# Performance work log

Measured on AMD Instinct MI355X. Metric: run time of the kernel, lower is better.

The kernel has to match this reference:

```python
"""Four-layer hybrid bidirectional encoder trunk.

Layer pattern (DEPTH=4): [A+B] -> [C] -> [A+B] -> [C], each token-mixer sub-layer
followed by a ConvFFN channel mixer.
  A: windowed grouped-query attention (|t-s|<=128) with per-head sink logit, banded blocks.
  B: LongNet-style dilated sliding-window attention, head groups (w,d) in
     {(128,1),(512,4),(2048,16)}, keys gathered by stride, group outputs merged by
     softmax-denominator weights.
  C: differential attention (two softmax maps, learned lambda, per-head RMSNorm).
All softmax heads use ALiBi (-m_h*|t-s|). Every sub-layer: sandwich RMSNorm with
adaLN shift/scale (pre) and gate (post) from the conditioning vector c.

Inputs: x (BATCH, SEQ, D_MODEL), c (BATCH, D_MODEL) + stacked per-layer parameters.
Output: (BATCH, SEQ, D_MODEL).
"""
import math
import jax
import jax.numpy as jnp
from jax import lax

D_MODEL = 2048
BATCH = 2
SEQ = 4096
DEPTH = 4

HEAD_DIM = 128
N_MIX_HEADS = D_MODEL // HEAD_DIM
A_Q_HEADS = N_MIX_HEADS // 4
A_KV_HEADS = max(1, A_Q_HEADS // 2)
A_GROUP = A_Q_HEADS // A_KV_HEADS
A_RADIUS = 128
B_PAIRS = ((128, 1), (512, 4), (2048, 16))
B_N_GROUPS = len(B_PAIRS)
B_HEADS_PER_GROUP = (N_MIX_HEADS - A_Q_HEADS) // B_N_GROUPS
B_KV_HEADS = B_HEADS_PER_GROUP
AB_IN_WIDTH = HEAD_DIM * (A_Q_HEADS + 2 * A_KV_HEADS + B_N_GROUPS * B_HEADS_PER_GROUP + 2 * B_KV_HEADS)
AB_OUT_WIDTH = HEAD_DIM * (A_Q_HEADS + B_HEADS_PER_GROUP)
C_HEADS = D_MODEL // (2 * HEAD_DIM)
C_IN_WIDTH = 3 * D_MODEL
D_FF = (D_MODEL * 43 // 16 + 127) // 128 * 128
CONV_WIDTH = 3
QBLOCK = 128
EPS = 1e-6
NEG_INF = -1e30
N_EVEN = (DEPTH + 1) // 2
N_ODD = DEPTH // 2


def rms_norm(x, g):
    xf = x.astype(jnp.float32)
    y = xf * lax.rsqrt(jnp.mean(xf * xf, axis=-1, keepdims=True) + EPS)
    return (y * g.astype(jnp.float32)).astype(x.dtype)


def alibi_slopes(n):
    return 2.0 ** (-8.0 * jnp.arange(1, n + 1, dtype=jnp.float32) / n)


def banded_attention(q, k, v, radius, slopes, step, sink=None):
    """Bidirectional band attention |i-j|<=radius in blocks of `radius` queries.
    q: (Z, L, Hk, G, Dh); k, v: (Z, L, Hk, Dh); slopes/sink: (Hk, G).
    ALiBi distance = step*|i-j|. Returns out (Z, L, Hk, G, Dh), log-denominator (Z, L, Hk, G)."""
    z, length, hk, g, dh = q.shape
    nb = -(-length // radius)
    pad = nb * radius - length
    qb = jnp.pad(q, ((0, 0), (0, pad), (0, 0), (0, 0), (0, 0))).reshape(z, nb, radius, hk, g, dh)
    kv_pad = ((0, 0), (radius, radius + pad), (0, 0), (0, 0))

    def windows(t):
        tb = jnp.pad(t, kv_pad).reshape(z, nb + 2, radius, hk, dh)
        return jnp.concatenate([tb[:, :-2], tb[:, 1:-1], tb[:, 2:]], axis=2)

    kw, vw = windows(k), windows(v)
    s = jnp.einsum('znqhgd,znkhd->znhgqk', qb, kw).astype(jnp.float32) * (dh ** -0.5)
    qpos = jnp.arange(nb * radius).reshape(nb, radius)
    kpos = jnp.arange(nb)[:, None] * radius - radius + jnp.arange(3 * radius)[None, :]
    dist = jnp.abs(kpos[:, None, :] - qpos[:, :, None])
    valid = (dist <= radius) & (kpos >= 0)[:, None, :] & (kpos < length)[:, None, :]
    bias = -(slopes.astype(jnp.float32)[None, :, :, None, None]
             * (step * dist).astype(jnp.float32)[:, None, None])
    s = jnp.where(valid[:, None, None], s + bias, NEG_INF)
    m = s.max(axis=-1)
    if sink is not None:
        sk = sink.astype(jnp.float32)[None, None, :, :, None]
        m = jnp.maximum(m, sk)
    p = jnp.exp(s - m[..., None])
    den = p.sum(axis=-1)
    if sink is not None:
        den = den + jnp.exp(sk - m)
    o = jnp.einsum('znhgqk,znkhd->znqhgd', p.astype(v.dtype), vw).astype(jnp.float32)
    den_t = jnp.transpose(den, (0, 1, 4, 2, 3))
    lse_t = jnp.transpose(m + jnp.log(den), (0, 1, 4, 2, 3))
    o = (o / den_t[..., None]).reshape(z, nb * radius, hk, g, dh)[:, :length]
    lse = lse_t.reshape(z, nb * radius, hk, g)[:, :length]
    return o.astype(q.dtype), lse


def fold_stride(t, d):
    b, s = t.shape[0], t.shape[1]
    rest = t.shape[2:]
    t = jnp.moveaxis(t.reshape((b, s // d, d) + rest), 2, 1)
    return t.reshape((b * d, s // d) + rest)


def unfold_stride(t, d, b):
    l = t.shape[1]
    rest = t.shape[2:]
    t = jnp.moveaxis(t.reshape((b, d, l) + rest), 1, 2)
    return t.reshape((b, l * d) + rest)


def local_dilated_mixer(h, w_in, w_out, sink):
    """Mixers A and B as parallel head groups of one combined projection."""
    b, s, _ = h.shape
    proj = h @ w_in
    sizes = [A_Q_HEADS * HEAD_DIM, A_KV_HEADS * HEAD_DIM, A_KV_HEADS * HEAD_DIM,
             B_N_GROUPS * B_HEADS_PER_GROUP * HEAD_DIM, B_KV_HEADS * HEAD_DIM, B_KV_HEADS * HEAD_DIM]
    idx = [sum(sizes[:i + 1]) for i in range(len(sizes) - 1)]
    qa, ka, va, qb, kb, vb = jnp.split(proj, idx, axis=-1)
    slopes = alibi_slopes(N_MIX_HEADS)

    qa = qa.reshape(b, s, A_KV_HEADS, A_GROUP, HEAD_DIM)
    ka = ka.reshape(b, s, A_KV_HEADS, HEAD_DIM)
    va = va.reshape(b, s, A_KV_HEADS, HEAD_DIM)
    oa, _ = banded_attention(qa, ka, va, A_RADIUS, slopes[:A_Q_HEADS].reshape(A_KV_HEADS, A_GROUP), 1,
                             sink=sink.reshape(A_KV_HEADS, A_GROUP))
    oa = oa.reshape(b, s, A_Q_HEADS * HEAD_DIM)

    qb = qb.reshape(b, s, B_N_GROUPS, B_HEADS_PER_GROUP, HEAD_DIM)
    kb = kb.reshape(b, s, B_KV_HEADS, HEAD_DIM)
    vb = vb.reshape(b, s, B_KV_HEADS, HEAD_DIM)
    outs, lses = [], []
    for gi, (window, dil) in enumerate(B_PAIRS):
        radius = window // (2 * dil)
        start = A_Q_HEADS + gi * B_HEADS_PER_GROUP
        sl = slopes[start:start + B_HEADS_PER_GROUP][:, None]
        o, lse = banded_attention(fold_stride(qb[:, :, gi], dil)[:, :, :, None, :],
                                  fold_stride(kb, dil), fold_stride(vb, dil), radius, sl, dil)
        outs.append(unfold_stride(o[:, :, :, 0], dil, b))
        lses.append(unfold_stride(lse[..., 0], dil, b))
    wts = jax.nn.softmax(jnp.stack(lses, axis=0), axis=0)
    ob = jnp.sum(wts[..., None] * jnp.stack(outs, axis=0).astype(jnp.float32), axis=0)
    ob = ob.astype(h.dtype).reshape(b, s, B_HEADS_PER_GROUP * HEAD_DIM)
    return jnp.concatenate([oa, ob], axis=-1) @ w_out


def diff_attention(h, w_in, w_out, lam_params, subln_g, lambda_init):
    """Mixer C: dense bidirectional differential attention, swept in query blocks."""
    b, s, _ = h.shape
    q, k, v = jnp.split(h @ w_in, 3, axis=-1)
    q = q.reshape(b, s, C_HEADS, 2, HEAD_DIM)
    k = k.reshape(b, s, C_HEADS, 2, HEAD_DIM)
    v = v.reshape(b, s, C_HEADS, 2 * HEAD_DIM)
    lp = lam_params.astype(jnp.float32)
    lam = jnp.exp(jnp.sum(lp[0] * lp[1])) - jnp.exp(jnp.sum(lp[2] * lp[3])) + lambda_init
    slopes = alibi_slopes(C_HEADS)
    nb = s // QBLOCK
    qblocks = jnp.moveaxis(q.reshape(b, nb, QBLOCK, C_HEADS, 2, HEAD_DIM), 1, 0)
    kpos = jnp.arange(s)
    scale = HEAD_DIM ** -0.5

    def block(args):
        qblk, start = args
        sc = jnp.einsum('bqhjd,bkhjd->bhjqk', qblk, k).astype(jnp.float32) * scale
        qpos = start + jnp.arange(QBLOCK)
        dist = jnp.abs(qpos[:, None] - kpos[None, :]).astype(jnp.float32)
        sc = sc - slopes[None, :, None, None, None] * dist
        a = jax.nn.softmax(sc, axis=-1)
        attn = a[:, :, 0] - lam * a[:, :, 1]
        return jnp.einsum('bhqk,bkhe->bqhe', attn.astype(v.dtype), v)

    o = lax.map(block, (qblocks, jnp.arange(nb) * QBLOCK))
    o = jnp.moveaxis(o, 0, 1).reshape(b, s, C_HEADS, 2 * HEAD_DIM)
    o = rms_norm(o, subln_g) * (1.0 - lambda_init)
    return o.reshape(b, s, D_MODEL) @ w_out


def conv_ffn(h, w_up, conv_w, conv_b, w_down):
    """Gated MLP with centred depthwise conv (width 3) on the activated branch."""
    gate, up = jnp.split(h @ w_up, 2, axis=-1)
    gp = jnp.pad(gate, ((0, 0), (1, 1), (0, 0)))
    gate = gp[:, :-2] * conv_w[0] + gp[:, 1:-1] * conv_w[1] + gp[:, 2:] * conv_w[2] + conv_b
    return (jax.nn.gelu(gate, approximate=True) * up) @ w_down


def setup_inputs(seed: int = 0) -> dict:
    key = jax.random.key(seed)
    ks = jax.random.split(key, 16)

    def nrm(k, shape, scale):
        return jax.random.normal(k, shape, jnp.float32) * scale

    return {
        "x": nrm(ks[0], (BATCH, SEQ, D_MODEL), 1.0),
        "c": nrm(ks[1], (BATCH, D_MODEL), 1.0),
        "ada_w": nrm(ks[2], (DEPTH, D_MODEL, 6 * D_MODEL), D_MODEL ** -0.5),
        "ada_b": nrm(ks[3], (DEPTH, 6 * D_MODEL), 0.02),
        "norm_g": 1.0 + nrm(ks[4], (DEPTH, 4, D_MODEL), 0.02),
        "ab_w_in": nrm(ks[5], (N_EVEN, D_MODEL, AB_IN_WIDTH), D_MODEL ** -0.5),
        "ab_w_out": nrm(ks[6], (N_EVEN, AB_OUT_WIDTH, D_MODEL), AB_OUT_WIDTH ** -0.5),
        "a_sink": nrm(ks[7], (N_EVEN, A_Q_HEADS), 0.5),
        "c_w_in": nrm(ks[8], (N_ODD, D_MODEL, C_IN_WIDTH), D_MODEL ** -0.5),
        "c_w_out": nrm(ks[9], (N_ODD, D_MODEL, D_MODEL), D_MODEL ** -0.5),
        "c_lambda": nrm(ks[10], (N_ODD, 4, HEAD_DIM), 0.1),
        "c_subln_g": 1.0 + nrm(ks[11], (N_ODD, 2 * HEAD_DIM), 0.02),
        "ffn_w_up": nrm(ks[12], (DEPTH, D_MODEL, 2 * D_FF), D_MODEL ** -0.5),
        "ffn_conv_w": nrm(ks[13], (DEPTH, CONV_WIDTH, D_FF), CONV_WIDTH ** -0.5),
        "ffn_conv_b": nrm(ks[14], (DEPTH, D_FF), 0.02),
        "ffn_w_down": nrm(ks[15], (DEPTH, D_FF, D_MODEL), D_FF ** -0.5),
    }


def reference(x, c, ada_w, ada_b, norm_g, ab_w_in, ab_w_out, a_sink, c_w_in, c_w_out,
              c_lambda, c_subln_g, ffn_w_up, ffn_conv_w, ffn_conv_b, ffn_w_down):
    cond = jax.nn.silu(c)
    for layer in range(DEPTH):
        mod = cond @ ada_w[layer] + ada_b[layer]
        sh1, sc1, g1, sh2, sc2, g2 = [m[:, None, :] for m in jnp.split(mod, 6, axis=-1)]
        h = rms_norm(x, norm_g[layer, 0]) * (1.0 + sc1) + sh1
        j = layer // 2
        if layer % 2 == 0:
            y = local_dilated_mixer(h, ab_w_in[j], ab_w_out[j], a_sink[j])
        else:
            lambda_init = 0.8 - 0.6 * math.exp(-0.3 * layer)
            y = diff_attention(h, c_w_in[j], c_w_out[j], c_lambda[j], c_subln_g[j], lambda_init)
        x = x + g1 * rms_norm(y, norm_g[layer, 1])
        h = rms_norm(x, norm_g[layer, 2]) * (1.0 + sc2) + sh2
        y = conv_ffn(h, ffn_w_up[layer], ffn_conv_w[layer], ffn_conv_b[layer], ffn_w_down[layer])
        x = x + g2 * rms_norm(y, norm_g[layer, 3])
    return x
```

## Files before the change

kernel.hip:

```cpp
#include <hip/hip_runtime.h>
#include <cstdio>
#include <cstdint>
namespace pg8 {
#define PG8_LAS __attribute__((address_space(3)))
typedef unsigned short bf16_t;
typedef short bf16x8 __attribute__((ext_vector_type(8)));
typedef float f32x4 __attribute__((ext_vector_type(4)));
typedef unsigned u32x4 __attribute__((ext_vector_type(4)));
constexpr int BM = 256, BK = 64, HALF = 128, HTB = HALF * BK * 2  , STAGE_BYTES = 8 * HTB, NXCD = 8, WGM = 8;

__host__ __device__ __forceinline__ int lds_byte(int r, int c) { const int st = (r >> 4) * 2 + (c >> 5), rr = r & 15, cc = c & 31, ob = rr * 64 + cc * 2; return st * 1024 + (ob ^ (((ob >> 9) & 1) << 5)); }
__host__ __device__ __forceinline__ void stage_rc(int b, int& R, int& C) { const int st = b / 1024, sb = b % 1024, swz = sb ^ (((sb >> 9) & 1) << 5); R = (st >> 1) * 16 + swz / 64; C = (st & 1) * 32 + (swz % 64) / 2; }
__host__ __device__ __forceinline__ int perm32(int rho) { const int n = rho >> 4, i = rho & 15; return 8 * (i >> 2) + 4 * n + (i & 3); }

struct Unit { int pm, pn; };
struct Gemm { const bf16_t* A; const bf16_t* Bt; int M, N, K; };

struct StaticOrder {
    int nM, nN, nwg, G, c;
    __host__ __device__ void init(int M, int N, int G_, int c_) { nM = M / BM; nN = N / BM; nwg = nM * nN; G = G_; c = c_; }
    __host__ __device__ bool next(int i, Unit& u) const {
        const long L = (long)i * G + c; if (L >= nwg) return false;
        int wgid = (int)L; { const int q = nwg / NXCD, r = nwg % NXCD, xcd = wgid % NXCD, off = wgid / NXCD; wgid = (xcd < r ? xcd * (q + 1) : r * (q + 1) + (xcd - r) * q) + off; }
        const int nig = WGM * nN, gid = wgid / nig, fm = gid * WGM, gsz = (nM - fm) < WGM ? (nM - fm) : WGM;
// ... 64 lines not shown
template <int CTRL> __device__ __forceinline__ float dpp_upd(float old, float x) { return __builtin_bit_cast(float, __builtin_amdgcn_update_dpp(__builtin_bit_cast(int, old), __builtin_bit_cast(int, x), CTRL, 0xf, 0xf, false)); }
__device__ __forceinline__ float gelu_tanh_mul(float v, float up) {
    const float e = __builtin_amdgcn_exp2f(v * fmaf(v * v, -0.10294324f, -2.3022082f));
    return v * up * __builtin_amdgcn_rcpf(1.f + e);
}
struct EpiAct {
    static constexpr bool PERM = true, AFTER_DRAIN = false;
    bf16_t* ACT; int dff; const float* cw; const float* cb; float* HG; float* HU; PG8_LAS float* bnd;
    __device__ __forceinline__ void operator()(const f32x4 (&acc)[2][2][4][2], const Unit& u, int wr, int wc, int fr, int fq) const {
        const int chl = wc * 32 + 8 * fq, ch = u.pn * 128 + chl;
        if (fr == 0) {
#pragma unroll
            for (int ai = 0; ai < 2; ++ai) { PG8_LAS float* p = bnd + ((2 * ai + wr) * 2 + 0) * 128 + chl; *(PG8_LAS f32x4*)p = acc[ai][0][0][0]; *(PG8_LAS f32x4*)(p + 4) = acc[ai][0][0][1]; } }
        if (fr == 15) {
#pragma unroll
            for (int ai = 0; ai < 2; ++ai) { PG8_LAS float* p = bnd + ((2 * ai + wr) * 2 + 1) * 128 + chl; *(PG8_LAS f32x4*)p = acc[ai][0][3][0]; *(PG8_LAS f32x4*)(p + 4) = acc[ai][0][3][1]; } }
        if (wr == 0 && fr <= 1) { float* p = HG + ((size_t)u.pm * 4 + fr) * dff + ch; *(f32x4*)p = acc[0][0][0][0]; *(f32x4*)(p + 4) = acc[0][0][0][1];
            if (fr == 0) { float* q = HU + ((size_t)u.pm * 2 + 0) * dff + ch; *(f32x4*)q = acc[0][1][0][0]; *(f32x4*)(q + 4) = acc[0][1][0][1]; } }
        if (wr == 1 && fr >= 14) { float* p = HG + ((size_t)u.pm * 4 + 2 + (fr - 14)) * dff + ch; *(f32x4*)p = acc[1][0][3][0]; *(f32x4*)(p + 4) = acc[1][0][3][1];
            if (fr == 15) { float* q = HU + ((size_t)u.pm * 2 + 1) * dff + ch; *(f32x4*)q = acc[1][1][3][0]; *(f32x4*)(q + 4) = acc[1][1][3][1]; } }
        f32x4 w0[2], w1[2], w2[2], bb[2];
#pragma unroll
        for (int n = 0; n < 2; ++n) { w0[n] = *(const f32x4*)(cw + ch + 4 * n); w1[n] = *(const f32x4*)(cw + dff + ch + 4 * n); w2[n] = *(const f32x4*)(cw + 2 * dff + ch + 4 * n); bb[n] = *(const f32x4*)(cb + ch + 4 * n); }
        asm volatile("s_waitcnt lgkmcnt(0)" ::: "memory"); __builtin_amdgcn_s_barrier(); asm volatile("" ::: "memory");
        f32x4 bp[2][2], bn[2][2];
#pragma unroll
        for (int ai = 0; ai < 2; ++ai) { const int c = 2 * ai + wr;
#pragma unroll
            for (int n = 0; n < 2; ++n) {
                bp[ai][n] = c > 0 ? *(const PG8_LAS f32x4*)(bnd + ((c - 1) * 2 + 1) * 128 + chl + 4 * n) : (f32x4){0.f, 0.f, 0.f, 0.f};
                bn[ai][n] = c < 3 ? *(const PG8_LAS f32x4*)(bnd + ((c + 1) * 2 + 0) * 128 + chl + 4 * n) : (f32x4){0.f, 0.f, 0.f, 0.f}; } }
        const int row0 = u.pm * BM + wr * 64 + fr;
#pragma unroll
        for (int ai = 0; ai < 2; ++ai)
#pragma unroll
            for (int m = 0; m < 4; ++m) {
                unsigned pk[4];
#pragma unroll
                for (int n = 0; n < 2; ++n) { float r[4];
#pragma unroll
                    for (int i = 0; i < 4; ++i) {
                        const float g = acc[ai][0][m][n][i];
                        const float oldp = (m == 0) ? bp[ai][n][i] : dpp_mov<0x121>(acc[ai][0][m == 0 ? 0 : m - 1][n][i]);
                        const float gp = dpp_upd<0x111>(oldp, g);
                        const float oldn = (m == 3) ? bn[ai][n][i] : dpp_mov<0x12F>(acc[ai][0][m == 3 ? 3 : m + 1][n][i]);
                        const float gn = dpp_upd<0x101>(oldn, g);
                        const float a = fmaf(w0[n][i], gp, fmaf(w1[n][i], g, fmaf(w2[n][i], gn, bb[n][i])));
                        r[i] = gelu_tanh_mul(a, acc[ai][1][m][n][i]);
                    }
                    pk[2 * n] = cvt_pk_bf16(r[0], r[1]); pk[2 * n + 1] = cvt_pk_bf16(r[2], r[3]); }
                u32x4 w; w.x = pk[0]; w.y = pk[1]; w.z = pk[2]; w.w = pk[3];
                *(u32x4*)(ACT + (size_t)(row0 + ai * HALF + m * 16) * dff + ch) = w;
            }
    }
};
template <class Epi, class Sched, bool ALIGN_EPI = false, bool SP2 = false>
__device__ __forceinline__ void gemm_phase(PG8_LAS unsigned char* lds, const Gemm g, const Sched& S, const Epi& E) {
    int tid_ = threadIdx.x; asm volatile("" : "+v"(tid_));
    const int tid = tid_, wid = __builtin_amdgcn_readfirstlane(tid >> 6), lane = tid & 63, wr = wid >> 2, wc = wid & 3, fr = lane & 15, fq = lane >> 4;
    const int K = g.K, nt = K / BK;
    unsigned voffA[2], voffB[2];
#pragma unroll
    for (int i = 0; i < 2; ++i) { int R, C; stage_rc(tid * 16 + i * 8192, R, C); const int Rb = Epi::PERM ? ((R & ~31) + perm32(R & 31)) : R;
        voffA[i] = (unsigned)(R * K + C) * 2u; voffB[i] = (unsigned)(Rb * K + C) * 2u; }
    const size_t kstep = (size_t)(BK * 2);
    const size_t hstep = (size_t)HALF * K * 2;
    const size_t tstep = 2 * hstep;
    const unsigned ldsw = (unsigned)wid * 1024u;
    const int aoff = lds_byte(wr * 64 + fr, fq * 8), boff = lds_byte(wc * 32 + fr, fq * 8);
#define PG8_SA(b, h) (((b) * 2 + (h)) * HTB)
#define PG8_SB(b, h) ((4 + (b) * 2 + (h)) * HTB)
#define PG8_STAGE(bufoff, gbase, voff) do { _Pragma("unroll") for (int _i = 0; _i < 2; ++_i) \
        __builtin_amdgcn_global_load_lds((const unsigned*)((const char*)(gbase) + (voff)[_i]), (PG8_LAS unsigned*)(lds + (bufoff) + ldsw + _i * 8192), 16, 0, 0); } while (0)
#define PG8_LDA(dst, b, h) do { _Pragma("unroll") for (int m = 0; m < 4; ++m) _Pragma("unroll") for (int k = 0; k < 2; ++k) dst[m][k] = *(const PG8_LAS bf16x8*)(lds + PG8_SA(b, h) + aoff + m * 2048 + k * 1024); } while (0)
#define PG8_LDB(dst, b, h) do { _Pragma("unroll") for (int n = 0; n < 2; ++n) _Pragma("unroll") for (int k = 0; k < 2; ++k) dst[n][k] = *(const PG8_LAS bf16x8*)(lds + PG8_SB(b, h) + boff + n * 2048 + k * 1024); } while (0)
#define PG8_MMA(ai, bj, At, Bt) do { __builtin_amdgcn_s_setprio(1); _Pragma("unroll") for (int m = 0; m < 4; ++m) _Pragma("unroll") for (int n = 0; n < 2; ++n) _Pragma("unroll") for (int k = 0; k < 2; ++k) \
        acc[ai][bj][m][n] = __builtin_amdgcn_mfma_f32_16x16x32_bf16(Bt[n][k], At[m][k], acc[ai][bj][m][n], 0, 0, 0); __builtin_amdgcn_s_setprio(0); } while (0)
#define PG8_WAIT_V(n) asm volatile("s_waitcnt vmcnt(" #n ")" ::: "memory")
#define PG8_WAIT_L(n) asm volatile("s_waitcnt lgkmcnt(" #n ")" ::: "memory")
#define PG8_BAR __builtin_amdgcn_s_barrier()
#define PG8_SCHED __builtin_amdgcn_sched_barrier(0)
    Unit cur, nxt; int ui = 0;
    if (!S.next(0, cur)) return;
    f32x4 acc[2][2][4][2];
#pragma unroll
    for (int a = 0; a < 2; ++a)
#pragma unroll
        for (int b = 0; b < 2; ++b)
#pragma unroll
            for (int m = 0; m < 4; ++m)
#pragma unroll
                for (int n = 0; n < 2; ++n) acc[a][b][m][n] = (f32x4){0.f, 0.f, 0.f, 0.f};
    bf16x8 At[4][2], B0[2][2], B1[2][2];
    const char* cA = (const char*)g.A + (size_t)cur.pm * tstep; const char* cB = (const char*)g.Bt + (size_t)cur.pn * tstep;
    S.a_ready(cur);
    if constexpr (SP2) {
        PG8_STAGE(PG8_SB(0, 0), cB, voffB); PG8_STAGE(PG8_SB(0, 1), cB + hstep, voffB); PG8_STAGE(PG8_SA(0, 0), cA, voffA); PG8_STAGE(PG8_SA(0, 1), cA + hstep, voffA);
        if (wr == 1) PG8_BAR;
        PG8_WAIT_V(2); PG8_BAR;
        PG8_STAGE(PG8_SB(1, 0), cB + kstep, voffB); PG8_STAGE(PG8_SA(1, 0), cA + kstep, voffA); PG8_STAGE(PG8_SB(1, 1), cB + hstep + kstep, voffB);
        PG8_WAIT_V(6); PG8_BAR;
    } else {
        PG8_STAGE(PG8_SB(0, 0), cB, voffB); PG8_STAGE(PG8_SA(0, 0), cA, voffA); PG8_STAGE(PG8_SB(0, 1), cB + hstep, voffB); PG8_STAGE(PG8_SA(0, 1), cA + hstep, voffA);
        if (wr == 1) PG8_BAR;
        PG8_WAIT_V(4); PG8_BAR;
        PG8_STAGE(PG8_SB(1, 0), cB + kstep, voffB); PG8_STAGE(PG8_SA(1, 0), cA + kstep, voffA); PG8_STAGE(PG8_SB(1, 1), cB + hstep + kstep, voffB);
// ... 474 lines not shown
      if ((t) >= 1) {                                                                                                                             \
        const int sp_ = ((TP) ^ 1) * 4 + pr; const char* ps_ = lds + PU_PS + sp_ * 4096 + lane * 16;                                              \
        const bf16x8 pa0 = *(const bf16x8*)(ps_), pa1 = *(const bf16x8*)(ps_ + 1024), pa2 = *(const bf16x8*)(ps_ + 2048), pa3 = *(const bf16x8*)(ps_ + 3072); \
        if (__builtin_amdgcn_readfirstlane(__float_as_int(FL[sp_])) != 0) {                                                                       \
          _Pragma("unroll") for (int r = 0; r < 16; ++r) { const float al_ = AL[sp_ * 32 + crow(r, hi)];                                          \
            _Pragma("unroll") for (int d = 0; d < 8; ++d) o[d][r] *= al_; } }                                                                     \
        pv_pipe(o, vb0 + ((TP) ^ 1) * 32768, pa0, pa1, pa2, pa3);                                                                                 \
        pv_pipe(o + 4, vb0 + ((TP) ^ 1) * 32768 + 16384, pa0, pa1, pa2, pa3);                                                                     \
      }                                                                                                                                           \
      SBAR(); if ((t) < NT) PWRITEV(TP); SYNC_ONLY(); } while (0)
    for (int t = 0; t <= NT; t += 2) { VSTEP(t, 0); if (t + 1 <= NT) VSTEP(t + 1, 1); }
#undef VSTEP
    asm volatile("s_waitcnt lgkmcnt(0)" ::: "memory"); __syncthreads();
    float rli[16];
#pragma unroll
    for (int r = 0; r < 16; ++r) rli[r] = __builtin_amdgcn_rcpf(LL[pr * 32 + crow(r, hi)]);
    ATT_GAS float* Ow = a.O + (long)(pr * QBLK) * a.ldo;
#pragma unroll
    for (int r = 0; r < 16; ++r) { const int orow = crow(r, hi);
#pragma unroll
      for (int d0 = 0; d0 < 8; ++d0) Ow[(long)orow * a.ldo + d0 * 32 + r32] = o[d0][r] * rli[r]; }
  }
  __syncthreads();
#undef PLOADK
#undef PLOADV
#undef PWRITEK
#undef PWRITEV
#undef SYNC_ONLY
}
#undef KSWZ
#undef SBAR
}
constexpr int DM = 2048, BATCH = 2, SEQ = 4096, DEPTH = 4, M = BATCH * SEQ;
constexpr int AB_IN = 3584, AB_OUT = 1024, C_IN = 6144, DFF = 5504, UPW = 2 * DFF, MODW = 6 * DM;
constexpr float EPS = 1e-6f;
constexpr int NWAVES = 8;
constexpr size_t MiB = 1u << 20;
constexpr size_t WS_CTL = 0, CTL_ZERO_BYTES = 2 * MiB;
constexpr size_t WS_MOD = 2 * MiB;
constexpr size_t WS_PART = 3 * MiB;
constexpr size_t WS_NRM = 12 * MiB;
constexpr size_t WS_WABIN = 16 * MiB;
constexpr size_t WS_WABOUT = 44 * MiB;
constexpr size_t WS_WCIN = 52 * MiB;
constexpr size_t WS_WCOUT = 100 * MiB;
constexpr size_t WS_WUP = 116 * MiB;
constexpr size_t WS_WDOWN = 288 * MiB;
constexpr size_t WS_H = 376 * MiB;
constexpr size_t WS_PROJ = 408 * MiB;
constexpr size_t WS_ATT = 504 * MiB;
constexpr size_t WS_LSE = WS_ATT + 64 * MiB;
constexpr size_t WS_O = 632 * MiB;
constexpr size_t WS_Y = 664 * MiB;
constexpr size_t WS_HG = 728 * MiB;
constexpr size_t WS_HU = 732 * MiB;
constexpr size_t WS_ACT = 900 * MiB;
constexpr size_t WS_END = 986 * MiB;
static_assert(WS_PART + (size_t)DEPTH * 16 * BATCH * MODW * 4 <= WS_WABIN, "ws map");
static_assert(WS_WABIN + (size_t)2 * AB_IN * DM * 2 <= WS_WABOUT && WS_WABOUT + (size_t)2 * DM * AB_OUT * 2 <= WS_WCIN, "ws map");
static_assert(WS_WCIN + (size_t)2 * C_IN * DM * 2 <= WS_WCOUT && WS_WCOUT + (size_t)2 * DM * DM * 2 <= WS_WUP, "ws map");
static_assert(WS_WUP + (size_t)4 * UPW * DM * 2 <= WS_WDOWN && WS_WDOWN + (size_t)4 * DM * DFF * 2 <= WS_H, "ws map");
static_assert(WS_H + (size_t)M * DM * 2 <= WS_PROJ && WS_PROJ + (size_t)M * C_IN * 2 <= WS_ATT && WS_ATT + (size_t)2 * M * DM * 4 <= WS_O, "ws map");
static_assert(WS_ATT + (size_t)3 * M * 512 * 4 <= WS_LSE && WS_LSE + (size_t)3 * M * 4 * 4 <= WS_O, "ws map");
static_assert(WS_O + (size_t)M * DM * 2 <= WS_Y && WS_Y + (size_t)M * DM * 4 <= WS_HG && WS_HG + (size_t)(M / 256) * 4 * DFF * 4 <= WS_HU && WS_HU + (size_t)(M / 256) * 2 * DFF * 4 <= WS_ACT && WS_ACT + (size_t)M * DFF * 2 <= WS_END, "ws map");
constexpr int CW_BAR = 4096;
constexpr int RING_OFF = 0, RING_BYTES = 131072;
constexpr int LDSCTL_OFF = RING_BYTES, MISC_OFF = LDSCTL_OFF + 320, BND_OFF = LDSCTL_OFF + 1024;
constexpr int LDS_BYTES = 147456;
static_assert(att::SHM_ATTN <= RING_BYTES && att::PU_LDS <= RING_BYTES, "attention LDS fits the ring region");

#define GAS __attribute__((address_space(1)))
#define LAS __attribute__((address_space(3)))
typedef unsigned short bf16;
typedef unsigned v4u __attribute__((ext_vector_type(4)));
typedef unsigned v2u __attribute__((ext_vector_type(2)));
typedef float f32x4 __attribute__((ext_vector_type(4)));
typedef GAS unsigned gu32;
#define LDS_WAIT() asm volatile("s_waitcnt lgkmcnt(0)" ::: "memory")
__device__ __forceinline__ unsigned pk2(float lo, float hi) { unsigned r; asm volatile("v_cvt_pk_bf16_f32 %0, %1, %2" : "=v"(r) : "v"(lo), "v"(hi)); return r; }
__device__ __forceinline__ float bf_lo(unsigned w) { return __uint_as_float(w << 16); }
__device__ __forceinline__ float bf_hi(unsigned w) { return __uint_as_float(w & 0xffff0000u); }
#define XB_TMO      128
#define XB_XCNT(j)  (256  + 64 * (j))
#define XB_XSUB(j)  (1280 + 64 * (j))
#define XB_XGEN(j)  (2304 + 64 * (j))
#define XB_TOP      3328
#define XB_TOPGEN   3392
#define XCD_BAR_WORDS 3456
#define XB_SPIN_CAP (1u << 18)

__device__ __forceinline__ unsigned xb_ld(unsigned* p)              { return __hip_atomic_load(p, __ATOMIC_RELAXED, __HIP_MEMORY_SCOPE_AGENT); }
__device__ __forceinline__ unsigned xb_add(unsigned* p, unsigned v) { return __hip_atomic_fetch_add(p, v, __ATOMIC_RELAXED, __HIP_MEMORY_SCOPE_AGENT); }
__device__ __forceinline__ unsigned xb_xcc_id() { return (unsigned)__builtin_amdgcn_s_getreg((3 << 11) | 20) & 0xFu; }
#define XB_SPIN(cond, bar) do { unsigned _sp = 0; while (cond) { __builtin_amdgcn_s_sleep(1); \
    if ((++_sp & 255u) == 0u) { if (xb_ld(&(bar)[XB_TMO])) break; if (_sp > XB_SPIN_CAP) { atomicAdd(&(bar)[XB_TMO], 1u); break; } } } } while (0)

struct XcdBarrier {
    unsigned* bar; unsigned x;
    volatile LAS unsigned* st;
};

__device__ __forceinline__ XcdBarrier xcd_barrier_post(unsigned* bar, volatile LAS unsigned* st) {
    XcdBarrier b; b.bar = bar; b.x = xb_xcc_id(); b.st = st;
    if (threadIdx.x == 0) (void)xb_add(&bar[XB_XCNT(b.x)], 1u);
    return b;
}
__device__ __forceinline__ void xcd_barrier_complete(unsigned* bar, unsigned x, unsigned& nloc, unsigned& nx) {
    const unsigned G = gridDim.x * gridDim.y * gridDim.z;
    unsigned sum, cnt, mine, sp = 0u;
    for (;;) {
        sum = 0u; cnt = 0u; mine = 0u;
#pragma unroll
        for (unsigned j = 0; j < 16; ++j) { const unsigned c = xb_ld(&bar[XB_XCNT(j)]); sum += c; cnt += (c > 0u) ? 1u : 0u; mine = (j == x) ? c : mine; }
        if (sum == G) break;
        __builtin_amdgcn_s_sleep(1);
        if ((++sp & 255u) == 0u) { if (xb_ld(&bar[XB_TMO])) break; if (sp > XB_SPIN_CAP) { atomicAdd(&bar[XB_TMO], 1u); break; } }
    }
    nloc = mine > 0u ? mine : 1u; nx = cnt > 0u ? cnt : 1u;
}

__device__ __forceinline__ void xcd_barrier(const XcdBarrier& b) {
    asm volatile("s_waitcnt vmcnt(0)" ::: "memory");
    __syncthreads();
    if (threadIdx.x == 0) {
        unsigned* bar = b.bar;
        __builtin_amdgcn_s_waitcnt(0);
        unsigned nloc = b.st[0], nx = b.st[1];
        if (nloc == 0u) { xcd_barrier_complete(bar, b.x, nloc, nx); b.st[0] = nloc; b.st[1] = nx; }
        const unsigned old = xb_add(&bar[XB_XSUB(b.x)], 1u);
        const unsigned gen = old / nloc;
        if (old + 1u == (gen + 1u) * nloc) {
            __builtin_amdgcn_fence(__ATOMIC_RELEASE, "agent");
            asm volatile("s_waitcnt vmcnt(0)" ::: "memory");
            const unsigned og = xb_add(&bar[XB_TOP], 1u);
            const unsigned tg = og / nx;
            if (og + 1u == (tg + 1u) * nx) xb_add(&bar[XB_TOPGEN], 1u);
            else XB_SPIN(xb_ld(&bar[XB_TOPGEN]) == tg, bar);
            __builtin_amdgcn_fence(__ATOMIC_ACQUIRE, "agent");
            xb_add(&bar[XB_XGEN(b.x)], 1u);
            asm volatile("s_waitcnt vmcnt(0)" ::: "memory");
        } else {
            XB_SPIN(xb_ld(&bar[XB_XGEN(b.x)]) == gen, bar);
            __builtin_amdgcn_fence(__ATOMIC_ACQUIRE, "agent");
            asm volatile("s_waitcnt vmcnt(0)" ::: "memory");
        }
    }
    __syncthreads();
}
struct Frame {
    LAS unsigned char* lds; char* ldsg;
    int tid, lane, wave, G, gw, NGW;
    const float *x, *c, *ada_w, *ada_b, *norm_g, *ab_w_in, *ab_w_out, *a_sink, *c_w_in, *c_w_out, *c_lambda, *c_subln_g, *w_up, *conv_w, *conv_b, *w_down;
    float* out; unsigned char* ws;
};
#define PHASE_IDS() int tid = threadIdx.x; asm volatile("" : "+v"(tid)); const int lane = tid & 63, wave = __builtin_amdgcn_readfirstlane(tid >> 6), gw = (int)blockIdx.x * NWAVES + wave; (void)lane; (void)gw
__device__ __forceinline__ float wave_sum(float v) {
#pragma unroll
    for (int o = 1; o < 64; o <<= 1) v += __shfl_xor(v, o);
    return v;
}
__device__ __forceinline__ void transpose_item(const float* W, int K, int N, bf16* WT, LAS float* scr, int item, int lane, int remap = 0) {
    const int nblk = N / 32, kb = item / nblk, nb = item % nblk, k0 = 64 * kb, n0 = 32 * nb;
    int d0 = n0; if (remap) { const int isup = n0 >= DFF, c0 = n0 - isup * DFF; d0 = (c0 >> 7) * 256 + isup * 128 + (c0 & 127); }
#pragma unroll 8
    for (int i = 0; i < 32; ++i) { const int kk = 2 * i + (lane >> 5); scr[kk * 33 + (lane & 31)] = W[(size_t)(k0 + kk) * N + n0 + (lane & 31)]; }
    LDS_WAIT(); asm volatile("" ::: "memory");
    const int c = lane & 7;
#pragma unroll
    for (int j = 0; j < 4; ++j) { const int n = (lane >> 3) + 8 * j; const LAS float* s = scr + (8 * c) * 33 + n;
        v4u o; o.x = pk2(s[0 * 33], s[1 * 33]); o.y = pk2(s[2 * 33], s[3 * 33]); o.z = pk2(s[4 * 33], s[5 * 33]); o.w = pk2(s[6 * 33], s[7 * 33]);
        *(GAS v4u*)(WT + (size_t)(d0 + n) * K + k0 + 8 * c) = o; }
    LDS_WAIT(); asm volatile("" ::: "memory");
}
__device__ __forceinline__ float silu_f(float v) { return v / (1.f + __expf(-v)); }

__device__ __forceinline__ void p0a_prologue(Frame& F) {
    PHASE_IDS();
    LAS float* scr = (LAS float*)(F.lds + RING_OFF + wave * 16384);
    constexpr int I_ABIN = (DM / 64) * (AB_IN / 32), I_ABOUT = (AB_OUT / 64) * (DM / 32), I_CIN = (DM / 64) * (C_IN / 32), I_COUT = (DM / 64) * (DM / 32),
                  I_UP = (DM / 64) * (UPW / 32), I_DOWN = (DFF / 64) * (DM / 32);
    constexpr int NT_ITEMS = 2 * I_ABIN + 2 * I_ABOUT + 2 * I_CIN + 2 * I_COUT + 4 * I_UP + 4 * I_DOWN;
    bf16* wabin = (bf16*)(F.ws + WS_WABIN); bf16* wabout = (bf16*)(F.ws + WS_WABOUT); bf16* wcin = (bf16*)(F.ws + WS_WCIN); bf16* wcout = (bf16*)(F.ws + WS_WCOUT);
    bf16* wup = (bf16*)(F.ws + WS_WUP); bf16* wdown = (bf16*)(F.ws + WS_WDOWN);
    for (int it = gw; it < NT_ITEMS; it += F.NGW) {
        int r = it;
        if (r < 2 * I_ABIN) { const int j = r / I_ABIN; transpose_item(F.ab_w_in + (size_t)j * DM * AB_IN, DM, AB_IN, wabin + (size_t)j * AB_IN * DM, scr, r % I_ABIN, lane); continue; } r -= 2 * I_ABIN;
        if (r < 2 * I_ABOUT) { const int j = r / I_ABOUT; transpose_item(F.ab_w_out + (size_t)j * AB_OUT * DM, AB_OUT, DM, wabout + (size_t)j * DM * AB_OUT, scr, r % I_ABOUT, lane); continue; } r -= 2 * I_ABOUT;
        if (r < 2 * I_CIN) { const int j = r / I_CIN; transpose_item(F.c_w_in + (size_t)j * DM * C_IN, DM, C_IN, wcin + (size_t)j * C_IN * DM, scr, r % I_CIN, lane); continue; } r -= 2 * I_CIN;
        if (r < 2 * I_COUT) { const int j = r / I_COUT; transpose_item(F.c_w_out + (size_t)j * DM * DM, DM, DM, wcout + (size_t)j * DM * DM, scr, r % I_COUT, lane); continue; } r -= 2 * I_COUT;
        if (r < 4 * I_UP) { const int j = r / I_UP; transpose_item(F.w_up + (size_t)j * DM * UPW, DM, UPW, wup + (size_t)j * UPW * DM, scr, r % I_UP, lane, 1); continue; } r -= 4 * I_UP;
        { const int j = r / I_DOWN; transpose_item(F.w_down + (size_t)j * DFF * DM, DFF, DM, wdown + (size_t)j * DM * DFF, scr, r % I_DOWN, lane); }
    }
    float* part = (float*)(F.ws + WS_PART);
    constexpr int NCH = MODW / 256, NKC = 16, KCH = DM / NKC;
    for (int it = gw; it < DEPTH * NCH * NKC; it += F.NGW) {
        const int kc = it % NKC, nch = (it / NKC) % NCH, l = it / (NKC * NCH), k0 = kc * KCH;
        const float c0a = silu_f(F.c[k0 + lane]), c0b = silu_f(F.c[k0 + 64 + lane]), c1a = silu_f(F.c[DM + k0 + lane]), c1b = silu_f(F.c[DM + k0 + 64 + lane]);
        const float* wp = F.ada_w + ((size_t)l * DM + k0) * MODW + nch * 256 + 4 * lane;
        f32x4 a0 = {0.f, 0.f, 0.f, 0.f}, a1 = {0.f, 0.f, 0.f, 0.f};
#pragma unroll 8
        for (int k = 0; k < 64; ++k) { const f32x4 w = *(const f32x4*)(wp + (size_t)k * MODW); const float s0 = __shfl(c0a, k), s1 = __shfl(c1a, k); a0 += w * s0; a1 += w * s1; }
#pragma unroll 8
        for (int k = 0; k < 64; ++k) { const f32x4 w = *(const f32x4*)(wp + (size_t)(64 + k) * MODW); const float s0 = __shfl(c0b, k), s1 = __shfl(c1b, k); a0 += w * s0; a1 += w * s1; }
        float* pp = part + (((size_t)l * NKC + kc) * BATCH) * MODW + nch * 256 + 4 * lane;
        *(f32x4*)pp = a0; *(f32x4*)(pp + MODW) = a1;
    }
}
__device__ __forceinline__ void p0b_modreduce(Frame& F) {
    PHASE_IDS();
    const float* part = (const float*)(F.ws + WS_PART); float* mod = (float*)(F.ws + WS_MOD);
    for (int i = blockIdx.x * (NWAVES * 64) + tid; i < DEPTH * BATCH * MODW; i += F.G * NWAVES * 64) {
        const int n = i % MODW, b = (i / MODW) % BATCH, l = i / (MODW * BATCH);
        float s = F.ada_b[l * MODW + n];
#pragma unroll
        for (int kc = 0; kc < 16; ++kc) s += part[(((size_t)l * 16 + kc) * BATCH + b) * MODW + n];
        mod[i] = s;
    }
}
// ... 198 lines not shown
    F.lds = (LAS unsigned char*)lds; F.ldsg = (char*)lds;
    F.tid = threadIdx.x; F.lane = F.tid & 63; F.wave = __builtin_amdgcn_readfirstlane(F.tid >> 6);
    F.G = gridDim.x; F.gw = blockIdx.x * NWAVES + F.wave; F.NGW = F.G * NWAVES;
    F.x = args.in[0]; F.c = args.in[1]; F.ada_w = args.in[2]; F.ada_b = args.in[3]; F.norm_g = args.in[4]; F.ab_w_in = args.in[5]; F.ab_w_out = args.in[6]; F.a_sink = args.in[7];
    F.c_w_in = args.in[8]; F.c_w_out = args.in[9]; F.c_lambda = args.in[10]; F.c_subln_g = args.in[11]; F.w_up = args.in[12]; F.conv_w = args.in[13]; F.conv_b = args.in[14]; F.w_down = args.in[15];
    F.out = args.out; F.ws = args.ws;
    gu32* ctl = (gu32*)(F.ws + WS_CTL);
    for (int u = F.tid; u < (LDS_BYTES - LDSCTL_OFF) / 4; u += NWAVES * 64) ((LAS unsigned*)(F.lds + LDSCTL_OFF))[u] = 0u;
    __syncthreads();
    (void)xcd_barrier_post((unsigned*)(ctl + CW_BAR), (volatile LAS unsigned*)(F.lds + MISC_OFF) + 8);
#define GB() do { unsigned char* wsb_ = args.ws; asm volatile("" : "+s"(wsb_)); XcdBarrier bar_; bar_.bar = (unsigned*)(wsb_ + WS_CTL) + CW_BAR; bar_.x = xb_xcc_id(); \
        bar_.st = (volatile LAS unsigned*)(F.lds + MISC_OFF) + 8; xcd_barrier(bar_); } while (0)
    float* mod = (float*)(F.ws + WS_MOD);
    bf16* H = (bf16*)(F.ws + WS_H); bf16* PROJ = (bf16*)(F.ws + WS_PROJ); bf16* O = (bf16*)(F.ws + WS_O); bf16* Y = (bf16*)(F.ws + WS_Y);
    bf16* ACT = (bf16*)(F.ws + WS_ACT); float* AT = (float*)(F.ws + WS_ATT);

    DUP(1) p0a_prologue(F);
    GB();
    p0b_modreduce(F);
    GB();
    rows_pre(F, F.x, F.norm_g, mod + 1 * DM, mod + 0 * DM, H);
    GB();

    for (int s = 0; s < 8; ++s) {
        const int l = s >> 1, sub = s & 1, jl = l >> 1, even = !(l & 1);
        const float* modl = mod + (size_t)l * BATCH * MODW;
        if (sub == 0) {
            pg8::Gemm g; int N;
            if (even) { N = AB_IN; g.Bt = (const bf16*)(F.ws + WS_WABIN) + (size_t)jl * AB_IN * DM; } else { N = C_IN; g.Bt = (const bf16*)(F.ws + WS_WCIN) + (size_t)jl * C_IN * DM; }
            g.A = H; g.M = M; g.N = N; g.K = DM;
            pg8::StaticOrder S; S.init(M, N, F.G, (int)blockIdx.x);
            pg8::EpiBf16<0> E{PROJ, N, nullptr, 0, 0, 1.f};
            DUP(4) pg8::gemm_phase<pg8::EpiBf16<0>, pg8::StaticOrder, true, true>(F.lds + RING_OFF, g, S, E);
        } else {
            pg8::Gemm g; g.A = H; g.Bt = (const bf16*)(F.ws + WS_WUP) + (size_t)l * UPW * DM; g.M = M; g.N = UPW; g.K = DM;
            pg8::StaticOrder S; S.init(M, UPW, F.G, (int)blockIdx.x);
            pg8::EpiAct E{ACT, DFF, F.conv_w + (size_t)l * 3 * DFF, F.conv_b + (size_t)l * DFF, (float*)(F.ws + WS_HG), (float*)(F.ws + WS_HU), (LAS float*)(F.lds + BND_OFF)};
            DUP(4) pg8::gemm_phase<pg8::EpiAct, pg8::StaticOrder, true, true>(F.lds + RING_OFF, g, S, E);
        }
        GB();
        if (sub == 0) {
            if (even) { DUP(16) phase_attn_ab(F, jl); GB(); rows_bmerge(F, AT, (const float*)(F.ws + WS_LSE), O); }
            else { phase_cnorm(F); GB(); phase_attn_c(F, ctl + CW_QUEUE + 64 * jl); GB();
                rows_subln(F, AT, AT + (size_t)M * DM, F.c_lambda + (size_t)jl * 4 * 128, F.c_subln_g + (size_t)jl * 256, 0.8f - 0.6f * __expf(-0.3f * (float)l), O); }
            GB();
        }
        {
            pg8::Gemm g; int K;
            if (sub == 0) { if (even) { K = AB_OUT; g.Bt = (const bf16*)(F.ws + WS_WABOUT) + (size_t)jl * DM * AB_OUT; } else { K = DM; g.Bt = (const bf16*)(F.ws + WS_WCOUT) + (size_t)jl * DM * DM; } g.A = O; }
            else { K = DFF; g.Bt = (const bf16*)(F.ws + WS_WDOWN) + (size_t)l * DM * DFF; g.A = ACT; }
            g.M = M; g.N = DM; g.K = K;
            pg8::StaticOrder S; S.init(M, DM, F.G, (int)blockIdx.x);
            if (sub == 1) { pg8::Unit u0; if (S.next(0, u0)) actfix_panel(F, u0.pm, F.conv_w + (size_t)l * 3 * DFF, F.conv_b + (size_t)l * DFF, ACT); }
            pg8::EpiBf16<0> E{Y, DM, nullptr, 0, 0, 1.f};
            DUP(8) pg8::gemm_phase<pg8::EpiBf16<0>, pg8::StaticOrder, false, true>(F.lds + RING_OFF, g, S, E);
        }
        GB();
        {
            const float* xs = (s == 0) ? F.x : F.out;
            if (sub == 0) rows_post(F, Y, xs, F.out, modl + 2 * DM, F.norm_g + ((size_t)l * 4 + 1) * DM, F.norm_g + ((size_t)l * 4 + 2) * DM, modl + 4 * DM, modl + 3 * DM, H, true);
            else { const int ln = l + 1 < DEPTH ? l + 1 : l; const float* modn = mod + (size_t)ln * BATCH * MODW;
                rows_post(F, Y, xs, F.out, modl + 5 * DM, F.norm_g + ((size_t)l * 4 + 3) * DM, F.norm_g + ((size_t)ln * 4 + 0) * DM, modn + 1 * DM, modn + 0 * DM, H, l + 1 < DEPTH); }
        }
        if (s < 7) GB();
    }
#undef GB
}

extern "C" void kernel_launch(void* const* d_in, const int* in_sizes, int n_in, void* d_out, int out_size, void* d_ws, size_t ws_size, hipStream_t stream) {
    static int grid = 0;
    if (grid == 0) {
        if (n_in != 16 || in_sizes[0] != M * DM || out_size != M * DM || ws_size < WS_END) { fprintf(stderr, "kernel_launch: unexpected shapes (n_in %d, in0 %d, out %d, ws %zu < %zu)\n", n_in, n_in > 0 ? in_sizes[0] : -1, out_size, ws_size, (size_t)WS_END); grid = -1; return; }
        int dev = 0, cus = 0, per_cu = 0;
        if (hipGetDevice(&dev) != hipSuccess || hipDeviceGetAttribute(&cus, hipDeviceAttributeMultiprocessorCount, dev) != hipSuccess) { grid = -1; return; }
        if (hipFuncSetAttribute((const void*)enc_fwd, hipFuncAttributeMaxDynamicSharedMemorySize, LDS_BYTES) != hipSuccess) { fprintf(stderr, "kernel_launch: hipFuncSetAttribute failed\n"); grid = -1; return; }
        if (hipOccupancyMaxActiveBlocksPerMultiprocessor(&per_cu, (const void*)enc_fwd, NWAVES * 64, LDS_BYTES) != hipSuccess || per_cu < 1) { fprintf(stderr, "kernel_launch: occupancy query says %d\n", per_cu); }
        (void)hipGetLastError();
        grid = cus;
    }
    if (grid < 0) return;
    (void)hipMemsetAsync((char*)d_ws + WS_CTL, 0, CTL_ZERO_BYTES, stream);
    Args a{};
    for (int i = 0; i < 16; ++i) a.in[i] = (const float*)d_in[i];
    a.out = (float*)d_out; a.ws = (unsigned char*)d_ws;
    hipLaunchKernelGGL(enc_fwd, dim3(grid), dim3(NWAVES * 64), LDS_BYTES, stream, a);
}
```

Baseline: 4.350 ms.

## Fuse residual RMSNorm post-processing into output GEMM epilogue with cross-block row exchange

When the grid is 256 blocks, the output projection and down-projection GEMMs now apply the residual update, gate, sandwich RMSNorm and next adaLN modulation directly in their epilogue. This removes the bf16 Y round trip, one grid barrier and the separate rows_post pass. Row sum-of-squares partials are shared across the 8 column tiles through global memory and atomic counters with spin-waits. This relies on all blocks of a row panel being co-resident and adds inter-block spin latency. It also vectorises the weight transpose loads to float4.

```diff
diff --git a/kernel.hip b/kernel.hip
--- a/kernel.hip
+++ b/kernel.hip
@@ -140,6 +140,72 @@
                 u32x4 w; w.x = pk[0]; w.y = pk[1]; w.z = pk[2]; w.w = pk[3];
                 *(u32x4*)(ACT + (size_t)(row0 + ai * HALF + m * 16) * dff + ch) = w;
             }
+    }
+};
+
+struct EpiPost {
+    static constexpr bool PERM = true, AFTER_DRAIN = true;
+    const float* xs; float* xd; bf16_t* H; int ldc;
+    const float* gate; const float* nga; const float* ngb; const float* scale; const float* shift; int bstride, rows_per_batch;
+    float* xch1; float* xch2; unsigned* cnt1; unsigned* cnt2; float eps;
+    __device__ __forceinline__ void exchange(float* xch, unsigned* cnt, const Unit& u, PG8_LAS float* P, PG8_LAS float* R, int tid, int wid, int lane) const {
+        asm volatile("s_waitcnt lgkmcnt(0)" ::: "memory"); __builtin_amdgcn_s_barrier(); asm volatile("" ::: "memory");
+        if (tid < 256) { const float t = (P[tid * 4 + 0] + P[tid * 4 + 1]) + (P[tid * 4 + 2] + P[tid * 4 + 3]);
+            __hip_atomic_store((unsigned*)xch + ((size_t)u.pm * 8 + u.pn) * 256 + tid, __builtin_bit_cast(unsigned, t), __ATOMIC_RELAXED, __HIP_MEMORY_SCOPE_AGENT); }
+        if (wid < 4) { asm volatile("s_waitcnt vmcnt(0)" ::: "memory"); if (lane == 0) (void)__hip_atomic_fetch_add(cnt + 64 * u.pm, 1u, __ATOMIC_RELAXED, __HIP_MEMORY_SCOPE_AGENT); }
+        if (wid == 0) { unsigned sp = 0; while ((unsigned)__builtin_amdgcn_readfirstlane((int)__hip_atomic_load(cnt + 64 * u.pm, __ATOMIC_RELAXED, __HIP_MEMORY_SCOPE_AGENT)) < 32u) { __builtin_amdgcn_s_sleep(2); if (++sp > (1u << 22)) break; } }
+        asm volatile("s_waitcnt vmcnt(0) lgkmcnt(0)" ::: "memory"); __builtin_amdgcn_s_barrier(); asm volatile("" ::: "memory");
+        if (tid < 256) { float tot = 0.f;
+#pragma unroll
+            for (int q = 0; q < 8; ++q) tot += __builtin_bit_cast(float, __hip_atomic_load((unsigned*)xch + ((size_t)u.pm * 8 + q) * 256 + tid, __ATOMIC_RELAXED, __HIP_MEMORY_SCOPE_AGENT));
+            R[tid] = 1.f / sqrtf(tot * (1.f / 2048.f) + eps); }
+        asm volatile("s_waitcnt lgkmcnt(0)" ::: "memory"); __builtin_amdgcn_s_barrier(); asm volatile("" ::: "memory");
+    }
+    __device__ __forceinline__ void fused(f32x4 (&acc)[2][2][4][2], const Unit& u, int wr, int wc, int fr, int fq, PG8_LAS unsigned char* lds, int wid, int lane) const {
+        PG8_LAS float* P = (PG8_LAS float*)lds; PG8_LAS float* R = (PG8_LAS float*)(lds + 4096);
+        const int tid = wid * 64 + lane, b = (u.pm * BM) / rows_per_batch, col0 = u.pn * BM + wc * 32 + 8 * fq, rl0 = wr * 64 + fr;
+#pragma unroll
+        for (int ai = 0; ai < 2; ++ai)
+#pragma unroll
+            for (int m = 0; m < 4; ++m) { float s = 0.f;
+#pragma unroll
+                for (int bj = 0; bj < 2; ++bj)
+#pragma unroll
+                    for (int n = 0; n < 2; ++n) { const f32x4 v = acc[ai][bj][m][n]; s += (v[0] * v[0] + v[1] * v[1]) + (v[2] * v[2] + v[3] * v[3]); }
+                s += __shfl_xor(s, 16); s += __shfl_xor(s, 32);
+                if (fq == 0) P[(rl0 + ai * HALF + m * 16) * 4 + wc] = s; }
+        exchange(xch1, cnt1, u, P, R, tid, wid, lane);
+        f32x4 gn[2][2];
+#pragma unroll
+        for (int bj = 0; bj < 2; ++bj)
+#pragma unroll
+            for (int n = 0; n < 2; ++n) { const int c = col0 + bj * HALF + 4 * n; gn[bj][n] = *(const f32x4*)(gate + (size_t)b * bstride + c) * *(const f32x4*)(nga + c); }
+#pragma unroll
+        for (int ai = 0; ai < 2; ++ai)
+#pragma unroll
+            for (int m = 0; m < 4; ++m) { const int rl = rl0 + ai * HALF + m * 16; const size_t ro = (size_t)(u.pm * BM + rl) * ldc; const float r1 = R[rl]; float s = 0.f;
+#pragma unroll
+                for (int bj = 0; bj < 2; ++bj)
+#pragma unroll
+                    for (int n = 0; n < 2; ++n) { const int c = col0 + bj * HALF + 4 * n;
+                        const f32x4 v = *(const f32x4*)(xs + ro + c) + gn[bj][n] * (acc[ai][bj][m][n] * r1);
+                        *(f32x4*)(xd + ro + c) = v; acc[ai][bj][m][n] = v; s += (v[0] * v[0] + v[1] * v[1]) + (v[2] * v[2] + v[3] * v[3]); }
+                if (H) { s += __shfl_xor(s, 16); s += __shfl_xor(s, 32); if (fq == 0) P[rl * 4 + wc] = s; } }
+        if (!H) return;
+        exchange(xch2, cnt2, u, P, R, tid, wid, lane);
+        f32x4 hb[2][2], sh[2][2];
+#pragma unroll
+        for (int bj = 0; bj < 2; ++bj)
+#pragma unroll
+            for (int n = 0; n < 2; ++n) { const int c = col0 + bj * HALF + 4 * n; hb[bj][n] = *(const f32x4*)(ngb + c) * (*(const f32x4*)(scale + (size_t)b * bstride + c) + 1.f); sh[bj][n] = *(const f32x4*)(shift + (size_t)b * bstride + c); }
+#pragma unroll
+        for (int ai = 0; ai < 2; ++ai)
+#pragma unroll
+            for (int m = 0; m < 4; ++m) { const int rl = rl0 + ai * HALF + m * 16; const size_t ro = (size_t)(u.pm * BM + rl) * ldc; const float r2 = R[rl];
+#pragma unroll
+                for (int bj = 0; bj < 2; ++bj) { const f32x4 h0 = (acc[ai][bj][m][0] * r2) * hb[bj][0] + sh[bj][0], h1 = (acc[ai][bj][m][1] * r2) * hb[bj][1] + sh[bj][1];
+                    u32x4 w; w.x = cvt_pk_bf16(h0[0], h0[1]); w.y = cvt_pk_bf16(h0[2], h0[3]); w.z = cvt_pk_bf16(h1[0], h1[1]); w.w = cvt_pk_bf16(h1[2], h1[3]);
+                    *(u32x4*)(H + ro + col0 + bj * HALF) = w; } }
     }
 };
 template <class Epi, class Sched, bool ALIGN_EPI = false, bool SP2 = false>
@@ -720,6 +786,7 @@
 constexpr size_t WS_LSE = WS_ATT + 64 * MiB;
 constexpr size_t WS_O = 632 * MiB;
 constexpr size_t WS_Y = 664 * MiB;
+constexpr size_t WS_XCH = 736 * MiB;
 constexpr size_t WS_HG = 728 * MiB;
 constexpr size_t WS_HU = 732 * MiB;
 constexpr size_t WS_ACT = 900 * MiB;
@@ -731,6 +798,7 @@
 static_assert(WS_H + (size_t)M * DM * 2 <= WS_PROJ && WS_PROJ + (size_t)M * C_IN * 2 <= WS_ATT && WS_ATT + (size_t)2 * M * DM * 4 <= WS_O, "ws map");
 static_assert(WS_ATT + (size_t)3 * M * 512 * 4 <= WS_LSE && WS_LSE + (size_t)3 * M * 4 * 4 <= WS_O, "ws map");
 static_assert(WS_O + (size_t)M * DM * 2 <= WS_Y && WS_Y + (size_t)M * DM * 4 <= WS_HG && WS_HG + (size_t)(M / 256) * 4 * DFF * 4 <= WS_HU && WS_HU + (size_t)(M / 256) * 2 * DFF * 4 <= WS_ACT && WS_ACT + (size_t)M * DFF * 2 <= WS_END, "ws map");
+constexpr int CW_CNT = 16384;
 constexpr int CW_BAR = 4096;
 constexpr int RING_OFF = 0, RING_BYTES = 131072;
 constexpr int LDSCTL_OFF = RING_BYTES, MISC_OFF = LDSCTL_OFF + 320, BND_OFF = LDSCTL_OFF + 1024;
@@ -830,8 +898,11 @@
 __device__ __forceinline__ void transpose_item(const float* W, int K, int N, bf16* WT, LAS float* scr, int item, int lane, int remap = 0) {
     const int nblk = N / 32, kb = item / nblk, nb = item % nblk, k0 = 64 * kb, n0 = 32 * nb;
     int d0 = n0; if (remap) { const int isup = n0 >= DFF, c0 = n0 - isup * DFF; d0 = (c0 >> 7) * 256 + isup * 128 + (c0 & 127); }
-#pragma unroll 8
-    for (int i = 0; i < 32; ++i) { const int kk = 2 * i + (lane >> 5); scr[kk * 33 + (lane & 31)] = W[(size_t)(k0 + kk) * N + n0 + (lane & 31)]; }
+    f32x4 w[8];
+#pragma unroll
+    for (int i = 0; i < 8; ++i) w[i] = *(const f32x4*)(W + (size_t)(k0 + (lane >> 3) + 8 * i) * N + n0 + (lane & 7) * 4);
+#pragma unroll
+    for (int i = 0; i < 8; ++i) { LAS float* d = scr + ((lane >> 3) + 8 * i) * 33 + (lane & 7) * 4; d[0] = w[i].x; d[1] = w[i].y; d[2] = w[i].z; d[3] = w[i].w; }
     LDS_WAIT(); asm volatile("" ::: "memory");
     const int c = lane & 7;
 #pragma unroll
@@ -1136,15 +1207,22 @@
             g.M = M; g.N = DM; g.K = K;
             pg8::StaticOrder S; S.init(M, DM, F.G, (int)blockIdx.x);
             if (sub == 1) { pg8::Unit u0; if (S.next(0, u0)) actfix_panel(F, u0.pm, F.conv_w + (size_t)l * 3 * DFF, F.conv_b + (size_t)l * DFF, ACT); }
-            pg8::EpiBf16<0> E{Y, DM, nullptr, 0, 0, 1.f};
-            DUP(8) pg8::gemm_phase<pg8::EpiBf16<0>, pg8::StaticOrder, false, true>(F.lds + RING_OFF, g, S, E);
-        }
-        GB();
-        {
             const float* xs = (s == 0) ? F.x : F.out;
-            if (sub == 0) rows_post(F, Y, xs, F.out, modl + 2 * DM, F.norm_g + ((size_t)l * 4 + 1) * DM, F.norm_g + ((size_t)l * 4 + 2) * DM, modl + 4 * DM, modl + 3 * DM, H, true);
-            else { const int ln = l + 1 < DEPTH ? l + 1 : l; const float* modn = mod + (size_t)ln * BATCH * MODW;
-                rows_post(F, Y, xs, F.out, modl + 5 * DM, F.norm_g + ((size_t)l * 4 + 3) * DM, F.norm_g + ((size_t)ln * 4 + 0) * DM, modn + 1 * DM, modn + 0 * DM, H, l + 1 < DEPTH); }
+            const int ln = (sub == 1 && l + 1 < DEPTH) ? l + 1 : l; const float* modn = mod + (size_t)ln * BATCH * MODW;
+            const float* gate = modl + (sub == 0 ? 2 : 5) * DM; const float* nga = F.norm_g + ((size_t)l * 4 + (sub == 0 ? 1 : 3)) * DM;
+            const float* ngb = (sub == 0) ? F.norm_g + ((size_t)l * 4 + 2) * DM : F.norm_g + ((size_t)ln * 4 + 0) * DM;
+            const float* scl = (sub == 0) ? modl + 4 * DM : modn + 1 * DM; const float* shf = (sub == 0) ? modl + 3 * DM : modn + 0 * DM;
+            const bool doH = (sub == 0) || (l + 1 < DEPTH);
+            if (F.G == 256) {
+                float* xch = (float*)(F.ws + WS_XCH) + (size_t)s * 2 * (M / 256) * 8 * 256; unsigned* cnt = (unsigned*)(ctl + CW_CNT) + (size_t)s * 2 * (M / 256) * 64;
+                pg8::EpiPost E{xs, F.out, doH ? H : nullptr, DM, gate, nga, ngb, scl, shf, MODW, SEQ, xch, xch + (M / 256) * 8 * 256, cnt, cnt + (M / 256) * 64, EPS};
+                DUP(8) pg8::gemm_phase<pg8::EpiPost, pg8::StaticOrder, false, true>(F.lds + RING_OFF, g, S, E);
+            } else {
+                pg8::EpiBf16<0> E{Y, DM, nullptr, 0, 0, 1.f};
+                pg8::gemm_phase<pg8::EpiBf16<0>, pg8::StaticOrder, false, true>(F.lds + RING_OFF, g, S, E);
+                GB();
+                rows_post(F, Y, xs, F.out, gate, nga, ngb, scl, shf, H, doH);
+            }
         }
         if (s < 7) GB();
     }
```

Result: faster. 4.228 ms (-2.8%).
